# Kernel tuning notes

Hardware: AMD Instinct MI355X
Metric: run time of the kernel (lower is better)

The kernel has to match this reference:

```python
import jax
import jax.numpy as jnp
from jax import lax

D_MODEL = 1024
BATCH = 16
SEQ = 2048
DEPTH = 4

GRID_W = 64
CTX_LEN = 256
QBLK = 128
ROPE_THETA = 10000.0
EPS = 1e-6
NEG = -1e30
DH = 64
N_BRANCH = 4
BR_WIDTH = 8 * DH
H_A = 8
Q_LORA = 256
KV_LORA = 128
NOPE_A = 64
ROPE_A = 32
V_A = 64
H_B = 8
KV_B = 2
WINDOW = 128
H_C = 8
KH_MAX = 8
KW = 16
H_D = 8
KV_D = 2
D_FF = 256 * (-(-8 * D_MODEL // (3 * 256)))
MOD_CHUNKS = 6

IN_SPLITS = (
    ('a_cq', Q_LORA), ('a_ckv', KV_LORA), ('a_kr', ROPE_A),
    ('b_q', H_B * DH), ('b_k', KV_B * DH), ('b_v', KV_B * DH),
    ('c_q', H_C * DH), ('c_k', H_C * DH), ('c_v', H_C * DH),
    ('d_q', H_D * DH), ('d_k', KV_D * DH), ('d_v', KV_D * DH),
    ('gate', N_BRANCH * D_MODEL),
)
IN_COLS = sum(w for _, w in IN_SPLITS)


def rmsnorm(x, g):
    xf = x.astype(jnp.float32)
    y = xf * lax.rsqrt(jnp.mean(xf * xf, axis=-1, keepdims=True) + EPS)
    return (y * g.astype(jnp.float32)).astype(x.dtype)


def split_cols(p):
    out = {}
    off = 0
    for name, w in IN_SPLITS:
        out[name] = p[..., off:off + w]
        off += w
    return out


def heads(t, h):
    return t.reshape(t.shape[0], t.shape[1], h, t.shape[-1] // h)


def rope_1d(x, pos):
    d = x.shape[-1]
    inv = ROPE_THETA ** (-jnp.arange(d // 2, dtype=jnp.float32) * 2.0 / d)
    ang = pos.astype(jnp.float32)[:, None] * inv[None, :]
    cos = jnp.cos(ang)[:, None, :]
    sin = jnp.sin(ang)[:, None, :]
    xf = x.astype(jnp.float32)
    x1, x2 = xf[..., :d // 2], xf[..., d // 2:]
    return jnp.concatenate([x1 * cos - x2 * sin, x2 * cos + x1 * sin], axis=-1).astype(x.dtype)


def axial_rope(x, rows_pos, cols_pos):
    h = x.shape[-1] // 2
    return jnp.concatenate([rope_1d(x[..., :h], rows_pos), rope_1d(x[..., h:], cols_pos)], axis=-1)


def attend_dense(q, k, v, scale, sink=None):
    B, Tq, Hkv, G, dk = q.shape
    nb = Tq // QBLK
    qb = jnp.moveaxis(q.reshape(B, nb, QBLK, Hkv, G, dk), 1, 0)

    def block(qi):
        s = jnp.einsum('bqhgd,bkhd->bhgqk', qi, k, preferred_element_type=jnp.float32) * scale
        if sink is not None:
            sk = jnp.broadcast_to(sink.astype(jnp.float32)[None, :, :, None, None], s.shape[:-1] + (1,))
            p = jax.nn.softmax(jnp.concatenate([s, sk], axis=-1), axis=-1)[..., :-1]
        else:
            p = jax.nn.softmax(s, axis=-1)
        return jnp.einsum('bhgqk,bkhd->bqhgd', p.astype(v.dtype), v)

    o = lax.map(block, qb)
    return jnp.moveaxis(o, 0, 1).reshape(B, Tq, Hkv * G * v.shape[-1])


def attend_window(q, k, v, ck, cv, sink, scale):
    B, T, Hkv, G, d = q.shape
    L = ck.shape[1]
    nb = T // QBLK
    pad = ((0, 0), (QBLK, QBLK), (0, 0), (0, 0))

    def band(t):
        tp = jnp.pad(t, pad).reshape(B, nb + 2, QBLK, Hkv, t.shape[-1])
        tb = jnp.concatenate([tp[:, :-2], tp[:, 1:-1], tp[:, 2:]], axis=2)
        return jnp.moveaxis(tb, 1, 0)

    kb, vb = band(k), band(v)
    qb = jnp.moveaxis(q.reshape(B, nb, QBLK, Hkv, G, d), 1, 0)
    qi = jnp.arange(QBLK)[:, None] + QBLK
    kj = jnp.arange(3 * QBLK)[None, :]
    near = jnp.abs(qi - kj) <= WINDOW
    nloc = 3 * QBLK

    def block(args):
        n, qn, kn, vn = args
        kabs = n * QBLK - QBLK + kj
        valid = near & (kabs >= 0) & (kabs < T)
        s_loc = jnp.einsum('bqhgd,bkhd->bhgqk', qn, kn, preferred_element_type=jnp.float32) * scale
        s_loc = jnp.where(valid, s_loc, NEG)
        s_ctx = jnp.einsum('bqhgd,bkhd->bhgqk', qn, ck, preferred_element_type=jnp.float32) * scale
        s_snk = jnp.broadcast_to(sink.astype(jnp.float32)[None, :, :, None, None], s_loc.shape[:-1] + (1,))
        p = jax.nn.softmax(jnp.concatenate([s_loc, s_ctx, s_snk], axis=-1), axis=-1)
        p_loc = p[..., :nloc].astype(v.dtype)
        p_ctx = p[..., nloc:nloc + L].astype(v.dtype)
        return jnp.einsum('bhgqk,bkhd->bqhgd', p_loc, vn) + jnp.einsum('bhgqk,bkhd->bqhgd', p_ctx, cv)

    o = lax.map(block, (jnp.arange(nb), qb, kb, vb))
    return jnp.moveaxis(o, 0, 1).reshape(B, T, Hkv * G * d)


def attend_neighbourhood(q, k, v, ck, cv, rpb, scale):
    B, T, H, d = q.shape
    rows = T // GRID_W
    kh = min(KH_MAX, rows)
    nk = kh * GRID_W
    kg = k.reshape(B, rows, GRID_W, H, d)
    vg = v.reshape(B, rows, GRID_W, H, d)
    qg = jnp.moveaxis(q.reshape(B, rows, GRID_W, H, d), 1, 0)
    qc = jnp.arange(GRID_W)
    c0 = jnp.clip(qc - KW // 2, 0, GRID_W - KW)
    kc = jnp.arange(nk) % GRID_W
    kr_off = jnp.arange(nk) // GRID_W
    col_ok = (kc[None, :] >= c0[:, None]) & (kc[None, :] < c0[:, None] + KW)
    dc_idx = jnp.clip(kc[None, :] - qc[:, None], -(KW - 1), KW - 1) + (KW - 1)
    L = ck.shape[1]

    def row(args):
        r, qr = args
        r0 = jnp.clip(r - kh // 2, 0, rows - kh)
        kr = lax.dynamic_slice_in_dim(kg, r0, kh, axis=1).reshape(B, nk, H, d)
        vr = lax.dynamic_slice_in_dim(vg, r0, kh, axis=1).reshape(B, nk, H, d)
        dr_idx = jnp.clip(r0 + kr_off - r, -(KH_MAX - 1), KH_MAX - 1) + (KH_MAX - 1)
        bias = rpb[:, dr_idx[None, :], dc_idx].astype(jnp.float32)
        s_loc = jnp.einsum('bqhd,bkhd->bhqk', qr, kr, preferred_element_type=jnp.float32) * scale + bias
        s_loc = jnp.where(col_ok, s_loc, NEG)
        s_ctx = jnp.einsum('bqhd,bkhd->bhqk', qr, ck, preferred_element_type=jnp.float32) * scale
        p = jax.nn.softmax(jnp.concatenate([s_loc, s_ctx], axis=-1), axis=-1)
        p_loc = p[..., :nk].astype(v.dtype)
        p_ctx = p[..., nk:nk + L].astype(v.dtype)
        return jnp.einsum('bhqk,bkhd->bqhd', p_loc, vr) + jnp.einsum('bhqk,bkhd->bqhd', p_ctx, cv)

    o = lax.map(row, (jnp.arange(rows), qg))
    return jnp.moveaxis(o, 0, 1).reshape(B, T, H * d)


def gated_merge(gate_pre, branches, w_branch, w_out):
    o = jnp.stack(branches, axis=2)
    up = jnp.einsum('btnw,nwd->btnd', o, w_branch)
    g = jax.nn.sigmoid(gate_pre.reshape(up.shape))
    return jnp.sum(g * up, axis=2) @ w_out


def swiglu(u, w1, w2):
    a, b = jnp.split(u @ w1, 2, axis=-1)
    return (jax.nn.silu(a) * b) @ w2


def token_mixers(ux, uc, rows_pos, cols_pos, ctx_out, w_in, g_a_q, g_a_kv, w_a_uq, w_a_ukv,
                 sink_b, rpb_c, g_d_q, g_d_k, w_branch, w_out):
    B, T, _ = ux.shape
    L = uc.shape[1]
    px = split_cols(ux @ w_in)
    pc = split_cols(uc @ w_in)
    rope = lambda t: axial_rope(t, rows_pos, cols_pos)
    g_b = H_B // KV_B
    g_d = H_D // KV_D
    s_a = (NOPE_A + ROPE_A) ** -0.5
    s_h = DH ** -0.5

    def mla_q(p):
        return heads(rmsnorm(p['a_cq'], g_a_q) @ w_a_uq, H_A)

    def mla_kv(p, rotate):
        kv = heads(rmsnorm(p['a_ckv'], g_a_kv) @ w_a_ukv, H_A)
        kr = p['a_kr'][:, :, None, :]
        if rotate:
            kr = rope(kr)
        k = jnp.concatenate([kv[..., :NOPE_A], jnp.broadcast_to(kr, kv.shape[:-1] + (ROPE_A,))], axis=-1)
        return k, kv[..., NOPE_A:]

    qa = mla_q(px)
    qa = jnp.concatenate([qa[..., :NOPE_A], rope(qa[..., NOPE_A:])], axis=-1)
    ka, va = mla_kv(px, True)
    kca, vca = mla_kv(pc, False)
    oa = attend_dense(qa[:, :, :, None], jnp.concatenate([ka, kca], axis=1),
                      jnp.concatenate([va, vca], axis=1), s_a)

    qb = rope(heads(px['b_q'], H_B)).reshape(B, T, KV_B, g_b, DH)
    kb = rope(heads(px['b_k'], KV_B))
    vb = heads(px['b_v'], KV_B)
    kcb = heads(pc['b_k'], KV_B)
    vcb = heads(pc['b_v'], KV_B)
    sink = sink_b.reshape(KV_B, g_b)
    ob = attend_window(qb, kb, vb, kcb, vcb, sink, s_h)

    kcc = heads(pc['c_k'], H_C)
    vcc = heads(pc['c_v'], H_C)
    oc = attend_neighbourhood(heads(px['c_q'], H_C), heads(px['c_k'], H_C), heads(px['c_v'], H_C),
                              kcc, vcc, rpb_c, s_h)

    qd = rope(rmsnorm(heads(px['d_q'], H_D), g_d_q)).reshape(B, T, KV_D, g_d, DH)
    kd = rope(rmsnorm(heads(px['d_k'], KV_D), g_d_k))
    vd = heads(px['d_v'], KV_D)
    kcd = rmsnorm(heads(pc['d_k'], KV_D), g_d_k)
    vcd = heads(pc['d_v'], KV_D)
    od = attend_dense(qd, jnp.concatenate([kd, kcd], axis=1), jnp.concatenate([vd, vcd], axis=1), s_h)

    yx = gated_merge(px['gate'], (oa, ob, oc, od), w_branch, w_out)
    if not ctx_out:
        return yx, None

    oca = attend_dense(mla_q(pc)[:, :, :, None], kca, vca, s_a)
    ocb = attend_dense(heads(pc['b_q'], H_B).reshape(B, L, KV_B, g_b, DH), kcb, vcb, s_h, sink)
    occ = attend_dense(heads(pc['c_q'], H_C)[:, :, :, None], kcc, vcc, s_h)
    ocd = attend_dense(rmsnorm(heads(pc['d_q'], H_D), g_d_q).reshape(B, L, KV_D, g_d, DH), kcd, vcd, s_h)
    yc = gated_merge(pc['gate'], (oca, ocb, occ, ocd), w_branch, w_out)
    return yx, yc


def setup_inputs(seed: int = 0) -> dict:
    key = jax.random.key(seed)
    ks = jax.random.split(key, 23)
    f32 = jnp.float32

    def nrm(k, shape, std):
        return jax.random.normal(k, shape, f32) * std

    def gain(k, n):
        return 1.0 + 0.05 * jax.random.normal(k, (DEPTH, n), f32)

    L = DEPTH
    return {
        'x': nrm(ks[0], (BATCH, SEQ, D_MODEL), 1.0),
        'c': nrm(ks[1], (BATCH, D_MODEL), 1.0),
        'ctx': nrm(ks[2], (BATCH, CTX_LEN, D_MODEL), 1.0),
        'c_ctx': nrm(ks[3], (D_MODEL,), 1.0),
        'w_mod': nrm(ks[4], (L, D_MODEL, MOD_CHUNKS * D_MODEL), 0.5 * D_MODEL ** -0.5),
        'b_mod': nrm(ks[5], (L, MOD_CHUNKS * D_MODEL), 0.02),
        'g_pre_mix': gain(ks[6], D_MODEL),
        'g_post_mix': gain(ks[7], D_MODEL),
        'g_pre_ffn': gain(ks[8], D_MODEL),
        'g_post_ffn': gain(ks[9], D_MODEL),
        'w_in': nrm(ks[10], (L, D_MODEL, IN_COLS), D_MODEL ** -0.5),
        'g_a_q': gain(ks[11], Q_LORA),
        'g_a_kv': gain(ks[12], KV_LORA),
        'w_a_uq': nrm(ks[13], (L, Q_LORA, H_A * (NOPE_A + ROPE_A)), Q_LORA ** -0.5),
        'w_a_ukv': nrm(ks[14], (L, KV_LORA, H_A * (NOPE_A + V_A)), KV_LORA ** -0.5),
        'sink_b': nrm(ks[15], (L, H_B), 0.5),
        'rpb_c': nrm(ks[16], (L, H_C, 2 * KH_MAX - 1, 2 * KW - 1), 0.2),
        'g_d_q': gain(ks[17], DH),
        'g_d_k': gain(ks[18], DH),
        'w_branch': nrm(ks[19], (L, N_BRANCH, BR_WIDTH, D_MODEL), BR_WIDTH ** -0.5),
        'w_out': nrm(ks[20], (L, D_MODEL, D_MODEL), D_MODEL ** -0.5),
        'w_ffn_in': nrm(ks[21], (L, D_MODEL, 2 * D_FF), D_MODEL ** -0.5),
        'w_ffn_out': nrm(ks[22], (L, D_FF, D_MODEL), D_FF ** -0.5),
    }
# ... rest of the reference not shown
```

## Files before the change

kernel.hip:

```cpp
#include <hip/hip_runtime.h>
#include <hip/hip_cooperative_groups.h>
#include <cstdio>
#include <cstdint>
namespace cg = cooperative_groups;

typedef unsigned short bf16_t;
typedef short bf16x8 __attribute__((ext_vector_type(8)));
typedef short bf16x4 __attribute__((ext_vector_type(4)));
typedef float f32x4 __attribute__((ext_vector_type(4)));
typedef float f32x2 __attribute__((ext_vector_type(2)));
typedef unsigned u32x2 __attribute__((ext_vector_type(2)));
typedef unsigned u32x4 __attribute__((ext_vector_type(4)));
#define DEV __device__ __forceinline__

constexpr int DM = 1024, NBATCH = 16, SEQ = 2048, CTX = 256, DEPTH = 4;
constexpr int NCH = 2, BPC = NBATCH / NCH, LAT_C = BPC * SEQ, CTX_C = BPC * CTX, MC = LAT_C + CTX_C, MTOT = MC * NCH;
constexpr int INC = 7584, NPROJ = 3584, NWIN = 7680, PJLD = 2816, DFF = 2816, VTROWS = 1280;
constexpr float LOG2E = 1.4426950408889634f;
constexpr int LST = 72;
constexpr int TILE_E = 128 * LST;
constexpr int SMEM_BYTES = 4 * TILE_E * 2 + 1024;

struct P {
    const float *x, *c, *ctx, *c_ctx, *w_mod, *b_mod, *g_pre_mix, *g_post_mix, *g_pre_ffn, *g_post_ffn, *w_in, *g_a_q, *g_a_kv,
        *w_a_uq, *w_a_ukv, *sink_b, *rpb_c, *g_d_q, *g_d_k, *w_branch, *w_out, *w_ffn_in, *w_ffn_out;
    float* out;
    bf16_t *WinT, *WuqT, *WukvT, *WbrT, *WoutT, *Wf1T, *Wf2T;
    float* mod; f32x2 *rt16, *rt8; float* hc;
    bf16_t *U, *YC, *PJ, *QA, *KN, *VT, *O, *MB, *ACT;
    unsigned char* G;
    unsigned* barw;
};

typedef __bf16 bf16v2 __attribute__((ext_vector_type(2)));
DEV unsigned pk_bf16(float lo, float hi) { bf16v2 v = __builtin_convertvector((f32x2){lo, hi}, bf16v2); return __builtin_bit_cast(unsigned, v); }
DEV float bf2f(unsigned short v) { return __uint_as_float(((unsigned)v) << 16); }
DEV void store4(bf16_t* p, f32x4 v) { u32x2 w; w.x = pk_bf16(v[0], v[1]); w.y = pk_bf16(v[2], v[3]); *(u32x2*)p = w; }
DEV void store8x2(bf16_t* g0, f32x4 v0, f32x4 v1, int fq) {
    unsigned ax = pk_bf16(v0[0], v0[1]), ay = pk_bf16(v0[2], v0[3]), bx = pk_bf16(v1[0], v1[1]), by = pk_bf16(v1[2], v1[3]);
    auto rx = __builtin_amdgcn_permlane16_swap(ax, bx, false, false);
    auto ry = __builtin_amdgcn_permlane16_swap(ay, by, false, false);
    u32x4 w; w.x = rx[0]; w.y = ry[0]; w.z = rx[1]; w.w = ry[1];
    *(u32x4*)(g0 + (fq & 1) * 16 + (fq >> 1) * 8) = w;
}
DEV float fexp2(float x) { return __builtin_amdgcn_exp2f(x); }
DEV float frcp(float x) { return __builtin_amdgcn_rcpf(x); }
DEV float wave_sum(float v) {
    v += __shfl_xor(v, 1); v += __shfl_xor(v, 2); v += __shfl_xor(v, 4); v += __shfl_xor(v, 8); v += __shfl_xor(v, 16); v += __shfl_xor(v, 32); return v;
}
DEV int ltid() { int t = threadIdx.x & 255; asm volatile("" : "+v"(t)); return t; }
DEV int uni(int v) { return __builtin_amdgcn_readfirstlane(v); }
DEV float xmax16(float x) { auto r = __builtin_amdgcn_permlane16_swap(__float_as_uint(x), __float_as_uint(x), false, false); return fmaxf(__uint_as_float(r[0]), __uint_as_float(r[1])); }
DEV float xmax32(float x) { auto r = __builtin_amdgcn_permlane32_swap(__float_as_uint(x), __float_as_uint(x), false, false); return fmaxf(__uint_as_float(r[0]), __uint_as_float(r[1])); }
DEV float xadd16(float x) { auto r = __builtin_amdgcn_permlane16_swap(__float_as_uint(x), __float_as_uint(x), false, false); return __uint_as_float(r[0]) + __uint_as_float(r[1]); }
DEV float xadd32(float x) { auto r = __builtin_amdgcn_permlane32_swap(__float_as_uint(x), __float_as_uint(x), false, false); return __uint_as_float(r[0]) + __uint_as_float(r[1]); }
DEV f32x4 mfma16(bf16x8 a, bf16x8 b, f32x4 c) { return __builtin_amdgcn_mfma_f32_16x16x32_bf16(a, b, c, 0, 0, 0); }

template <int NFT, bool SWAP>
DEV void gemm_mainloop(const bf16_t* __restrict__ A, int lda, const bf16_t* __restrict__ Bt, int ldb, int K, f32x4 (&acc)[NFT][4], bf16_t* sm) {
    const int tid = ltid(), lane = tid & 63, wid = uni(tid >> 6), wm = wid & 1, wn = wid >> 1, fr = lane & 15, fq = lane >> 4;
    unsigned char* sA = (unsigned char*)sm; unsigned char* sB = sA + 2 * 16384;
    const int lrow = tid >> 3, lc8 = (tid & 7) * 8;
    const int wofs = lrow * 128 + (((tid & 7) ^ (lrow & 7)) << 4);
    const bf16_t* ga = A + (size_t)lrow * lda + lc8;
    const bf16_t* gb = Bt + (size_t)lrow * ldb + lc8;
    u32x4 ra[4], rb[NFT];
#pragma unroll
    for (int ft = 0; ft < NFT; ++ft)
#pragma unroll
        for (int tt = 0; tt < 4; ++tt) acc[ft][tt] = (f32x4){0.f, 0.f, 0.f, 0.f};
#pragma unroll
    for (int i = 0; i < 4; ++i) ra[i] = *(const u32x4*)(ga + (size_t)(i * 32) * lda);
#pragma unroll
    for (int i = 0; i < NFT; ++i) rb[i] = *(const u32x4*)(gb + (size_t)(i * 32) * ldb);
#pragma unroll
    for (int i = 0; i < 4; ++i) *(u32x4*)(sA + wofs + i * 4096) = ra[i];
#pragma unroll
    for (int i = 0; i < NFT; ++i) *(u32x4*)(sB + wofs + i * 4096) = rb[i];
    const int nk = K >> 6;
    if (nk > 1) {
#pragma unroll
        for (int i = 0; i < 4; ++i) ra[i] = *(const u32x4*)(ga + (size_t)(i * 32) * lda + 64);
#pragma unroll
        for (int i = 0; i < NFT; ++i) rb[i] = *(const u32x4*)(gb + (size_t)(i * 32) * ldb + 64);
    }
    __syncthreads();
    const int rofs0 = ((0 + fq) ^ (fr & 7)) << 4, rofs1 = ((4 + fq) ^ (fr & 7)) << 4;
    for (int kt = 0; kt < nk; ++kt) {
        const int cur = kt & 1;
        if (kt + 1 < nk) {
            const int nx = cur ^ 1;
#pragma unroll
            for (int i = 0; i < 4; ++i) *(u32x4*)(sA + nx * 16384 + wofs + i * 4096) = ra[i];
#pragma unroll
            for (int i = 0; i < NFT; ++i) *(u32x4*)(sB + nx * 16384 + wofs + i * 4096) = rb[i];
        }
        if (kt + 2 < nk) {
            const int ko = (kt + 2) * 64;
#pragma unroll
            for (int i = 0; i < 4; ++i) ra[i] = *(const u32x4*)(ga + (size_t)(i * 32) * lda + ko);
#pragma unroll
            for (int i = 0; i < NFT; ++i) rb[i] = *(const u32x4*)(gb + (size_t)(i * 32) * ldb + ko);
        }
        __builtin_amdgcn_sched_barrier(0);
        const unsigned char* cA = sA + cur * 16384 + (wm * 64 + fr) * 128;
        const unsigned char* cB = sB + cur * 16384 + (wn * NFT * 16 + fr) * 128;
#pragma unroll
        for (int ks = 0; ks < 2; ++ks) {
            const int ro = ks ? rofs1 : rofs0;
            bf16x8 af[4], wf[NFT];
#pragma unroll
            for (int tt = 0; tt < 4; ++tt) af[tt] = *(const bf16x8*)(cA + tt * 2048 + ro);
#pragma unroll
            for (int ft = 0; ft < NFT; ++ft) wf[ft] = *(const bf16x8*)(cB + ft * 2048 + ro);
#pragma unroll
            for (int ft = 0; ft < NFT; ++ft)
#pragma unroll
                for (int tt = 0; tt < 4; ++tt) acc[ft][tt] = SWAP ? mfma16(af[tt], wf[ft], acc[ft][tt]) : mfma16(wf[ft], af[tt], acc[ft][tt]);
        }
        __syncthreads();
    }
}

DEV bool tile_xcd(int q, int x, int nM, int nN, int& m, int& n) {
    const int j = q >> 5, w = q & 31;
    const int pp = (((j >> 1) * 8 + x) << 1) + (j & 1);
    const int npn = nN >> 2;
    if (pp >= (nM >> 3) * npn) return false;
    const int pm = pp / npn, pn = pp - pm * npn;
    m = pm * 8 + (w & 7); n = pn * 4 + (w >> 3);
    return true;
}
#define TILE_LOOP(nM, nN) const int x_ = bid & 7, spx_ = G >> 3; int mt, nt; for (int q_ = bid >> 3; tile_xcd(q_, x_, nM, nN, mt, nt); q_ += spx_)

DEV int srccol(int mapid, int n) {
    switch (mapid) {
    case 0:
        if (n < 2816 || n >= 3584) { const int rho = n & 255; n = (n & ~255) + ((rho >> 5) & 3) * 64 + (rho >> 7) * 32 + (rho & 31); }
        if (n < 384) return n;
        if (n < 896) return n - 384 + 416;
        if (n < 1024) return n - 896 + 928;
        if (n < 1536) return n - 1024 + 1184;
        if (n < 2048) return n - 1536 + 1696;
        if (n < 2560) return n - 2048 + 2720;
        if (n < 2688) return n - 2560 + 3232;
        if (n < 2720) return n - 2688 + 384;
        if (n < 2816) return -1;
        if (n < 2944) return n - 2816 + 1056;
        if (n < 3456) return n - 2944 + 2208;
        if (n < 3584) return n - 3456 + 3360;
        return n - 3584 + 3488;
    case 1: if (n < 512) return (n >> 6) * 96 + (n & 63); { const int q = n - 512; return (q >> 5) * 96 + 64 + (q & 31); }
    case 2: if (n < 512) return (n >> 6) * 128 + (n & 63); { const int q = n - 512; return (q >> 6) * 128 + 64 + (q & 63); }
    case 4: { const int pn = n >> 8, s = (n >> 7) & 1, wc = (n >> 5) & 3, nn = (n >> 4) & 1, f = n & 15; return s * DFF + pn * 128 + wc * 32 + nn * 16 + f; }
    case 5: { const int rho = n & 255; return (n & ~255) + ((rho >> 5) & 3) * 64 + (rho >> 7) * 32 + (rho & 31); }
    default: return n;
    }
}
DEV void conv_tile(const float* __restrict__ src, int lds_, int K, bf16_t* __restrict__ dst, int n0, int k0, int mapid, const float* rowscale, float* st) {
    const int tid = ltid();
    {
        const int n = tid & 63, kk = tid >> 6; const int sc_ = srccol(mapid, n0 + n);
#pragma unroll
        for (int i = 0; i < 16; ++i) {
            const int k = kk * 16 + i;
            float v = sc_ >= 0 ? src[(size_t)(k0 + k) * lds_ + sc_] : 0.f;
            if (rowscale) v *= rowscale[k0 + k];
            st[k * 65 + n] = v;
        }
    }
    __syncthreads();
    {
        const int n = tid >> 2, kq = tid & 3; u32x4 w0, w1;
        const float* s = st + (kq * 16) * 65 + n;
        w0.x = pk_bf16(s[0 * 65], s[1 * 65]); w0.y = pk_bf16(s[2 * 65], s[3 * 65]); w0.z = pk_bf16(s[4 * 65], s[5 * 65]); w0.w = pk_bf16(s[6 * 65], s[7 * 65]);
        w1.x = pk_bf16(s[8 * 65], s[9 * 65]); w1.y = pk_bf16(s[10 * 65], s[11 * 65]); w1.z = pk_bf16(s[12 * 65], s[13 * 65]); w1.w = pk_bf16(s[14 * 65], s[15 * 65]);
        bf16_t* d = dst + (size_t)(n0 + n) * K + k0 + kq * 16;
        *(u32x4*)d = w0; *(u32x4*)(d + 8) = w1;
    }
    __syncthreads();
}
constexpr int CONV_TILES = 4880;
DEV void conv_job(const P& p, int layer, int t, float* st) {
    if (t < 1920) { conv_tile(p.w_in + (size_t)layer * DM * INC, INC, 1024, p.WinT, (t >> 4) * 64, (t & 15) * 64, 0, nullptr, st); return; }
    t -= 1920;
    if (t < 48) { conv_tile(p.w_a_uq + (size_t)layer * 256 * 768, 768, 256, p.WuqT, (t >> 2) * 64, (t & 3) * 64, 1, p.g_a_q + layer * 256, st); return; }
    t -= 48;
    if (t < 32) { conv_tile(p.w_a_ukv + (size_t)layer * 128 * 1024, 1024, 128, p.WukvT, (t >> 1) * 64, (t & 1) * 64, 2, p.g_a_kv + layer * 128, st); return; }
    t -= 32;
    if (t < 512) { conv_tile(p.w_branch + (size_t)layer * 4 * 512 * 1024, 1024, 2048, p.WbrT, (t >> 5) * 64, (t & 31) * 64, 5, nullptr, st); return; }
    t -= 512;
    if (t < 256) { conv_tile(p.w_out + (size_t)layer * 1024 * 1024, 1024, 1024, p.WoutT, (t >> 4) * 64, (t & 15) * 64, 5, nullptr, st); return; }
    t -= 256;
    if (t < 1408) { conv_tile(p.w_ffn_in + (size_t)layer * 1024 * 2 * DFF, 2 * DFF, 1024, p.Wf1T, (t >> 4) * 64, (t & 15) * 64, 4, nullptr, st); return; }
    t -= 1408;
    { const int nt = t / 44, kt = t - nt * 44; conv_tile(p.w_ffn_out + (size_t)layer * DFF * 1024, 1024, DFF, p.Wf2T, nt * 64, kt * 64, 5, nullptr, st); }
}

DEV void mod_item(const P& p, int item, unsigned char* smraw) {
    const int tid = ltid(), lane = tid & 63, wid = uni(tid >> 6);
    float* sc = (float*)smraw;
    const int l = item / 96, cgp = item - l * 96;
    for (int i = tid; i < 17 * 1024; i += 256) {
        const int r = i >> 10, k = i & 1023; const float v = r < 16 ? p.c[r * 1024 + k] : p.c_ctx[k];
        sc[i] = v * frcp(1.f + fexp2(-v * LOG2E));
    }
    __syncthreads();
    float acc[17];
#pragma unroll
    for (int r = 0; r < 17; ++r) acc[r] = 0.f;
    const float* w = p.w_mod + ((size_t)l * 1024 + wid * 256) * 6144 + cgp * 64 + lane;
    for (int k = 0; k < 256; k += 4) {
        const float w0 = w[(size_t)k * 6144], w1 = w[(size_t)(k + 1) * 6144], w2 = w[(size_t)(k + 2) * 6144], w3 = w[(size_t)(k + 3) * 6144];
#pragma unroll
        for (int r = 0; r < 17; ++r) { const f32x4 s = *(const f32x4*)(sc + r * 1024 + wid * 256 + k); acc[r] += s[0] * w0 + s[1] * w1 + s[2] * w2 + s[3] * w3; }
    }
    __syncthreads();
    float* red = (float*)smraw;
#pragma unroll
    for (int r = 0; r < 17; ++r) red[(wid * 17 + r) * 64 + lane] = acc[r];
    __syncthreads();
    for (int i = tid; i < 17 * 64; i += 256) {
        const int r = i >> 6, ci = i & 63;
        const float v = red[(0 * 17 + r) * 64 + ci] + red[(1 * 17 + r) * 64 + ci] + red[(2 * 17 + r) * 64 + ci] + red[(3 * 17 + r) * 64 + ci] + p.b_mod[l * 6144 + cgp * 64 + ci];
        p.mod[((size_t)l * 17 + r) * 6144 + cgp * 64 + ci] = v;
    }
    __syncthreads();
}

DEV void r_phase(const P& p, int mode, int layer, int vb, int VG, int g_lo, int g_hi, bool skipctx = false) {
    const int tid_ = ltid(), lane = tid_ & 63, wid = uni(tid_ >> 6);
    const int nw = VG * 4;
    for (int g = g_lo + vb * 4 + wid; g < g_hi; g += nw) {
        const int ch = g / MC, local = g - ch * MC;
        if (skipctx && local >= LAT_C) continue;
        const float* hin; float* hout; const float* mod;
        if (local < LAT_C) {
            const int idx = ch * LAT_C + local; const int b = idx >> 11;
            hin = (mode == 0 ? p.x : p.out) + (size_t)idx * 1024; hout = p.out + (size_t)idx * 1024; mod = p.mod + ((size_t)layer * 17 + b) * 6144;
        } else {
            const int idx = ch * CTX_C + local - LAT_C;
            hin = (mode == 0 ? p.ctx : p.hc) + (size_t)idx * 1024; hout = p.hc + (size_t)idx * 1024; mod = p.mod + ((size_t)layer * 17 + 16) * 6144;
        }
        f32x4 h[4];
#pragma unroll
        for (int i = 0; i < 2; ++i)
#pragma unroll
            for (int k = 0; k < 2; ++k) h[2 * i + k] = *(const f32x4*)(hin + i * 512 + lane * 8 + 4 * k);
        if (mode != 0) {
            f32x4 y[4]; float ss = 0.f;
            const bf16_t* yp = (mode == 1 ? p.YC + (size_t)local * 1024 : p.U + (size_t)g * 1024);
#pragma unroll
            for (int i = 0; i < 2; ++i) {
                const u32x4 w = *(const u32x4*)(yp + i * 512 + lane * 8);
                y[2 * i] = (f32x4){__uint_as_float(w.x << 16), __uint_as_float(w.x & 0xffff0000u), __uint_as_float(w.y << 16), __uint_as_float(w.y & 0xffff0000u)};
                y[2 * i + 1] = (f32x4){__uint_as_float(w.z << 16), __uint_as_float(w.z & 0xffff0000u), __uint_as_float(w.w << 16), __uint_as_float(w.w & 0xffff0000u)};
            }
#pragma unroll
            for (int i = 0; i < 4; ++i) ss += y[i][0] * y[i][0] + y[i][1] * y[i][1] + y[i][2] * y[i][2] + y[i][3] * y[i][3];
            ss = wave_sum(ss);
            const float rs = rsqrtf(ss * (1.f / 1024.f) + 1e-6f);
            const float* gp = (mode == 1 ? p.g_post_mix : p.g_post_ffn) + layer * 1024;
            const float* ga = mod + (mode == 1 ? 2048 : 5120);
#pragma unroll
            for (int i = 0; i < 2; ++i)
#pragma unroll
                for (int k = 0; k < 2; ++k) {
                    const int e = i * 512 + lane * 8 + 4 * k;
                    const f32x4 gg = *(const f32x4*)(gp + e), aa = *(const f32x4*)(ga + e);
                    h[2 * i + k] = h[2 * i + k] + aa * (y[2 * i + k] * rs * gg);
                }
        }
#pragma unroll
        for (int i = 0; i < 2; ++i)
#pragma unroll
            for (int k = 0; k < 2; ++k) *(f32x4*)(hout + i * 512 + lane * 8 + 4 * k) = h[2 * i + k];
        const int nl = (mode == 2) ? layer + 1 : layer;
        if (nl < DEPTH) {
            float ss = 0.f;
#pragma unroll
            for (int i = 0; i < 4; ++i) ss += h[i][0] * h[i][0] + h[i][1] * h[i][1] + h[i][2] * h[i][2] + h[i][3] * h[i][3];
            ss = wave_sum(ss);
            const float rs = rsqrtf(ss * (1.f / 1024.f) + 1e-6f);
            const float* gpre = (mode == 1 ? p.g_pre_ffn : p.g_pre_mix) + nl * 1024;
            const float* modn = (mode == 2) ? mod + 17 * 6144 : mod;
            const float* sh = modn + (mode == 1 ? 3072 : 0);
            const float* sc = modn + (mode == 1 ? 4096 : 1024);
#pragma unroll
            for (int i = 0; i < 2; ++i) {
                f32x4 u[2];
#pragma unroll
                for (int k = 0; k < 2; ++k) {
                    const int e = i * 512 + lane * 8 + 4 * k;
                    const f32x4 gg = *(const f32x4*)(gpre + e), s1 = *(const f32x4*)(sc + e), s0 = *(const f32x4*)(sh + e);
                    u[k] = h[2 * i + k] * rs * gg * (s1 + 1.f) + s0;
                }
                u32x4 w; w.x = pk_bf16(u[0][0], u[0][1]); w.y = pk_bf16(u[0][2], u[0][3]); w.z = pk_bf16(u[1][0], u[1][1]); w.w = pk_bf16(u[1][2], u[1][3]);
                *(u32x4*)(p.U + (size_t)g * 1024 + i * 512 + lane * 8) = w;
            }
        }
    }
}

DEV void gemm1_row(f32x4 (&v)[4], int row, int slab, bool lat, const P& p, int layer, int fq) {
    const bool hnorm = (slab >= 2048 && slab < 2688);
    const bool rope64 = lat && ((slab >= 384 && slab < 1024) || hnorm);
    const bool isq = (slab >= 384 && slab < 896) || (slab >= 1024 && slab < 1536) || (slab >= 2048 && slab < 2560);
    const float sc = isq ? 0.125f * LOG2E : 1.f;
    const bool kr = (slab == 2688);
    const int tok = row & 2047; const int pr = tok >> 6, pc = tok & 63;
    if (hnorm) {
        float ss = 0.f;
#pragma unroll
        for (int ft = 0; ft < 4; ++ft) ss += v[ft][0] * v[ft][0] + v[ft][1] * v[ft][1] + v[ft][2] * v[ft][2] + v[ft][3] * v[ft][3];
        ss += __shfl_xor(ss, 16); ss += __shfl_xor(ss, 32);
        const float rs = rsqrtf(ss * (1.f / 64.f) + 1e-6f);
        const float* g = (slab < 2560 ? p.g_d_q : p.g_d_k) + layer * 64;
#pragma unroll
        for (int ft = 0; ft < 4; ++ft) { const f32x4 gg = *(const f32x4*)(g + ft * 16 + fq * 4); v[ft] = v[ft] * rs * gg; }
    }
    if (rope64) {
#pragma unroll
        for (int j = 0; j < 4; ++j) {
            const int i = fq * 4 + j;
            f32x2 cs = p.rt16[pr * 16 + i]; float a = v[0][j], b = v[1][j];
            v[0][j] = a * cs[0] - b * cs[1]; v[1][j] = b * cs[0] + a * cs[1];
            cs = p.rt16[pc * 16 + i]; a = v[2][j]; b = v[3][j];
            v[2][j] = a * cs[0] - b * cs[1]; v[3][j] = b * cs[0] + a * cs[1];
        }
    }
    if (kr && lat) {
#pragma unroll
        for (int ft = 0; ft < 2; ++ft) {
            const int pos = ft == 0 ? pr : pc;
#pragma unroll
            for (int j = 0; j < 4; ++j) {
                const int i = (fq & 1) * 4 + j; const f32x2 cs = p.rt8[pos * 8 + i];
                const float xv = v[ft][j]; const float o = __shfl_xor(xv, 32);
                v[ft][j] = fq < 2 ? xv * cs[0] - o * cs[1] : xv * cs[0] + o * cs[1];
            }
        }
    }
    bf16_t* dst = p.PJ + (size_t)row * PJLD + slab;
    store8x2(dst, v[0] * sc, v[1] * sc, fq);
    if (!kr) store8x2(dst + 32, v[2] * sc, v[3] * sc, fq);
}
DEV void stage2_tile(const P& p, int mt, int j, unsigned char* smraw) {
    bf16_t* sm = (bf16_t*)smraw; float* s_rs = (float*)(smraw + 73728);
    const int tid = ltid(), lane = tid & 63, wid = uni(tid >> 6), wm = wid & 1, wn = wid >> 1, fr = lane & 15, fq = lane >> 4;
    const int m0 = mt * 128; const bool isq = j < 6; const bool lat = m0 < LAT_C;
    const int K = isq ? 256 : 128; const int acol = isq ? 0 : 256;
    {
        const int r = tid >> 1, hf = tid & 1; const int n = K >> 1;
        const bf16_t* src = p.PJ + (size_t)(m0 + r) * PJLD + acol + hf * n; float ss = 0.f;
        for (int i = 0; i < n; i += 8) {
            const u32x4 w = *(const u32x4*)(src + i);
#pragma unroll
            for (int q = 0; q < 4; ++q) { const float a = __uint_as_float(w[q] << 16), b = __uint_as_float(w[q] & 0xffff0000u); ss += a * a + b * b; }
        }
        ss += __shfl_xor(ss, 1);
        if (hf == 0) s_rs[r] = rsqrtf(ss / (float)K + 1e-6f);
    }
    __syncthreads();
    f32x4 acc[4][4];
    const bf16_t* A = p.PJ + (size_t)m0 * PJLD + acol;
    if (isq) {
        const int n0 = j * 128;
        gemm_mainloop<4, false>(A, PJLD, p.WuqT + (size_t)n0 * 256, 256, 256, acc, sm);
        const int slab = n0 + wn * 64; const float qs = 0.10206207261596577f * LOG2E;
#pragma unroll
        for (int tt = 0; tt < 4; ++tt) {
            const int lr = wm * 64 + tt * 16 + fr; const int row = m0 + lr; const float rs = s_rs[lr] * qs;
            const int tok = row & 2047; const int pr = tok >> 6, pc = tok & 63;
            f32x4 v[4] = {acc[0][tt], acc[1][tt], acc[2][tt], acc[3][tt]};
            if (slab >= 512 && lat) {
#pragma unroll
                for (int ft = 0; ft < 4; ++ft) {
                    const int pos = (ft & 1) == 0 ? pr : pc;
#pragma unroll
                    for (int jj = 0; jj < 4; ++jj) {
                        const int i = (fq & 1) * 4 + jj; const f32x2 cs = p.rt8[pos * 8 + i];
                        const float xv = v[ft][jj]; const float o = __shfl_xor(xv, 32);
                        v[ft][jj] = fq < 2 ? xv * cs[0] - o * cs[1] : xv * cs[0] + o * cs[1];
                    }
                }
            }
            bf16_t* dst = p.QA + (size_t)row * 768 + slab;
            store8x2(dst, v[0] * rs, v[1] * rs, fq); store8x2(dst + 32, v[2] * rs, v[3] * rs, fq);
        }
    } else {
        const int n0 = (j - 6) * 128;
        if (n0 < 512) {
            gemm_mainloop<4, false>(A, PJLD, p.WukvT + (size_t)n0 * 128, 128, 128, acc, sm);
#pragma unroll
            for (int tt = 0; tt < 4; ++tt) {
                const int lr = wm * 64 + tt * 16 + fr; const float rs = s_rs[lr];
                bf16_t* dst = p.KN + (size_t)(m0 + lr) * 512 + n0 + wn * 64;
                store8x2(dst, acc[0][tt] * rs, acc[1][tt] * rs, fq); store8x2(dst + 32, acc[2][tt] * rs, acc[3][tt] * rs, fq);
            }
        } else {
            gemm_mainloop<4, true>(A, PJLD, p.WukvT + (size_t)n0 * 128, 128, 128, acc, sm);
            const int vrow0 = 768 + (n0 - 512) + wn * 64;
#pragma unroll
            for (int t2 = 0; t2 < 2; ++t2) {
                const int lr = wm * 64 + t2 * 32 + fq * 4;
                const f32x4 rs0 = *(const f32x4*)(s_rs + lr), rs1 = *(const f32x4*)(s_rs + lr + 16);
                const int lp = wm * 64 + t2 * 32 + fq * 8;
#pragma unroll
                for (int ft = 0; ft < 4; ++ft) {
                    const f32x4 a = acc[ft][2 * t2] * rs0, b = acc[ft][2 * t2 + 1] * rs1;
                    u32x4 w; w.x = pk_bf16(a[0], a[1]); w.y = pk_bf16(a[2], a[3]); w.z = pk_bf16(b[0], b[1]); w.w = pk_bf16(b[2], b[3]);
                    *(u32x4*)(p.VT + (size_t)(vrow0 + ft * 16 + fr) * MC + m0 + lp) = w;
                }
            }
        }
    }
    __syncthreads();
}

template <int MODE>
DEV void attn_item(const P& p, int layer, int item, bool ctxq, unsigned char* smraw) {
    constexpr bool GQA = (MODE == 1 || MODE == 3);
    constexpr int DQK = (MODE == 0) ? 96 : 64, NKS = DQK / 32;
    constexpr int KRB = (MODE == 0) ? 256 : 128, KM = (MODE == 0) ? 15 : 7;
    constexpr int KT_B = 64 * KRB, VT_B = 64 * 128;
    unsigned char* Ks = smraw; unsigned char* Vs = smraw + 32768; float* bias_s = (float*)(smraw + 49152);
    const int tid = ltid(), lane = tid & 63, wid = uni(tid >> 6), fr = lane & 15, fq = lane >> 4;
    const int nqt = ctxq ? (GQA ? 8 : 2) : (GQA ? 64 : 16);
    const int nh = GQA ? 2 : 8;
    const int qt = item % nqt, hh = (item / nqt) % nh, lb = item / (nqt * nh);
    const int head = GQA ? hh * 4 + wid : hh;
    const int tok0 = GQA ? qt * 32 : qt * 128 + wid * 32;
    const int qrow0 = (ctxq ? LAT_C + lb * CTX : lb * SEQ) + tok0;
    bf16x8 qf[2][NKS];
#pragma unroll
    for (int q = 0; q < 2; ++q) {
        const int row = qrow0 + q * 16 + fr;
        if (MODE == 0) {
            qf[q][0] = *(const bf16x8*)(p.QA + (size_t)row * 768 + head * 64 + fq * 8);
            qf[q][1] = *(const bf16x8*)(p.QA + (size_t)row * 768 + head * 64 + 32 + fq * 8);
            qf[q][NKS - 1] = *(const bf16x8*)(p.QA + (size_t)row * 768 + 512 + head * 32 + fq * 8);
        } else {
            const int qoff = MODE == 1 ? 384 : (MODE == 2 ? 1024 : 2048);
#pragma unroll
            for (int ks = 0; ks < NKS; ++ks) qf[q][ks] = *(const bf16x8*)(p.PJ + (size_t)row * PJLD + qoff + head * 64 + ks * 32 + fq * 8);
        }
    }
    const int koff = MODE == 1 ? 896 + hh * 64 : (MODE == 2 ? 1536 + hh * 64 : 2560 + hh * 64);
    const int vrow0 = MODE == 0 ? 768 + hh * 64 : (MODE == 1 ? hh * 64 : (MODE == 2 ? 128 + hh * 64 : 640 + hh * 64));
    int ktlo = 0, nlat = 0;
    if (!ctxq) {
        if (MODE == 0 || MODE == 3) { ktlo = 0; nlat = 32; }
        else if (MODE == 1) { const int q0 = qt * 32; const int lo = max(0, q0 - 128), hi = min(SEQ - 1, q0 + 159); ktlo = lo >> 6; nlat = (hi >> 6) - ktlo + 1; }
        else { const int r0a = min(max(2 * qt - 4, 0), 24), r0b = min(max(2 * qt + 1 - 4, 0), 24); ktlo = r0a; nlat = r0b + 8 - r0a; }
    }
    const int nt = 4 + nlat;
    const int ntf = ctxq ? 4 : ((MODE == 0 || MODE == 3) ? 36 : (MODE == 1 ? 9 : 13));
    if (MODE == 2 && !ctxq) { for (int i = tid; i < 465; i += 256) bias_s[i] = p.rpb_c[(layer * 8 + hh) * 465 + i] * LOG2E; }

    u32x4 rk[NKS], rv[2];
    auto tile_krow = [&](int it) { it = min(it, nt - 1); return it < 4 ? LAT_C + lb * CTX + it * 64 : lb * SEQ + (ktlo + it - 4) * 64; };
    auto gload = [&](int it) {
        const int krow = tile_krow(it);
#pragma unroll
        for (int i = 0; i < NKS; ++i) {
            const int id = tid + i * 256;
            if (MODE == 0) {
                const int key = id / 12, c = id - key * 12;
                const bf16_t* src = c < 8 ? p.KN + (size_t)(krow + key) * 512 + hh * 64 + c * 8 : p.PJ + (size_t)(krow + key) * PJLD + 2688 + (c - 8) * 8;
                rk[i] = *(const u32x4*)src;
            } else {
                const int key = id >> 3, c = id & 7;
                rk[i] = *(const u32x4*)(p.PJ + (size_t)(krow + key) * PJLD + koff + c * 8);
            }
        }
#pragma unroll
        for (int i = 0; i < 2; ++i) { const int id = tid + i * 256; const int dv = id >> 3, c = id & 7; rv[i] = *(const u32x4*)(p.VT + (size_t)(vrow0 + dv) * MC + krow + c * 8); }
    };
    auto lstore = [&](int buf) {
#pragma unroll
        for (int i = 0; i < NKS; ++i) {
            const int id = tid + i * 256; int key, c;
            if (MODE == 0) { key = id / 12; c = id - key * 12; } else { key = id >> 3; c = id & 7; }
            *(u32x4*)(Ks + buf * KT_B + key * KRB + ((c ^ (key & KM)) << 4)) = rk[i];
// ... 434 lines not shown
__device__ __forceinline__ void xcd_barrier_complete(unsigned* bar, unsigned x, unsigned& nloc, unsigned& nx) {
    const unsigned G = gridDim.x * gridDim.y * gridDim.z;
    unsigned sum, cnt, mine, sp = 0u;
    for (;;) {
        sum = 0u; cnt = 0u; mine = 0u;
#pragma unroll
        for (unsigned j = 0; j < 16; ++j) { const unsigned c = xb_ld(&bar[XB_XCNT(j)]); sum += c; cnt += (c > 0u) ? 1u : 0u; mine = (j == x) ? c : mine; }
        if (sum == G) break;
        __builtin_amdgcn_s_sleep(1);
        if ((++sp & 255u) == 0u) { if (xb_ld(&bar[XB_TMO])) break; if (sp > XB_SPIN_CAP) { atomicAdd(&bar[XB_TMO], 1u); break; } }
    }
    nloc = mine > 0u ? mine : 1u; nx = cnt > 0u ? cnt : 1u;
}

__device__ __forceinline__ void xcd_barrier(const XcdBarrier& b) {
    asm volatile("s_waitcnt vmcnt(0)" ::: "memory");
    __syncthreads();
    if (threadIdx.x == 0) {
        unsigned* bar = b.bar;
        __builtin_amdgcn_s_waitcnt(0);
        unsigned nloc = b.st[0], nx = b.st[1];
        if (nloc == 0u) { xcd_barrier_complete(bar, b.x, nloc, nx); b.st[0] = nloc; b.st[1] = nx; }
        const unsigned old = xb_add(&bar[XB_XSUB(b.x)], 1u);
        const unsigned gen = old / nloc;
        if (old + 1u == (gen + 1u) * nloc) {
            __builtin_amdgcn_fence(__ATOMIC_RELEASE, "agent");
            asm volatile("s_waitcnt vmcnt(0)" ::: "memory");
            const unsigned og = xb_add(&bar[XB_TOP], 1u);
            const unsigned tg = og / nx;
            if (og + 1u == (tg + 1u) * nx) xb_add(&bar[XB_TOPGEN], 1u);
            else XB_SPIN(xb_ld(&bar[XB_TOPGEN]) == tg, bar);
            __builtin_amdgcn_fence(__ATOMIC_ACQUIRE, "agent");
            xb_add(&bar[XB_XGEN(b.x)], 1u);
            asm volatile("s_waitcnt vmcnt(0)" ::: "memory");
        } else {
            XB_SPIN(xb_ld(&bar[XB_XGEN(b.x)]) == gen, bar);
            __builtin_amdgcn_fence(__ATOMIC_ACQUIRE, "agent");
            asm volatile("s_waitcnt vmcnt(0)" ::: "memory");
        }
    }
    __syncthreads();
}

typedef const __attribute__((address_space(4))) P* PP;
#define FRESH_P PP q_ = pp0; asm volatile("" : "+s"(q_)); const P& p = *(const P*)q_;
#define FRESH_BG int bidL = bid, GL = G; asm volatile("" : "+s"(bidL), "+s"(GL));
constexpr int DYN_LDS = 2 * SMEM_BYTES + 64;
__global__ void __launch_bounds__(512, 2) mega(P pv_) {
    cg::grid_group grid = cg::this_grid();
    PP pp0 = (PP)__builtin_amdgcn_kernarg_segment_ptr();
    extern __shared__ __attribute__((aligned(16))) unsigned char lds_dyn[];
    const int half = __builtin_amdgcn_readfirstlane((int)threadIdx.x >> 8);
    unsigned char* smraw = lds_dyn + half * SMEM_BYTES;
    bf16_t* sm = (bf16_t*)smraw;
    PG8_LAS unsigned char* ldsL = (PG8_LAS unsigned char*)lds_dyn;
    const int bid = blockIdx.x, G = gridDim.x, vb = bid * 2 + half, VG = G * 2, tid = threadIdx.x & 255;
    {
        FRESH_P
        volatile LAS unsigned* xst = (volatile LAS unsigned*)(ldsL + 2 * SMEM_BYTES);
        if (threadIdx.x == 0) { xst[0] = 0u; xst[1] = 0u; }
        __syncthreads();
        const XcdBarrier xb0 = xcd_barrier_post(p.barw, xst);
        if (threadIdx.x == 0) xst[2] = xb0.x;
        __syncthreads();
    }
#define GBAR() do { FRESH_P XcdBarrier b_; b_.bar = p.barw; b_.st = (volatile LAS unsigned*)(ldsL + 2 * SMEM_BYTES); b_.x = b_.st[2]; xcd_barrier(b_); } while (0)

    { FRESH_P
    for (int i = vb * 256 + tid; i < 64 * 16 + 64 * 8; i += VG * 256) {
        if (i < 1024) { const int pos = i >> 4, k = i & 15; const float inv = fexp2(-(float)k * (13.287712379549449f / 16.f)); const float a = (float)pos * inv; p.rt16[i] = (f32x2){__cosf(a), __sinf(a)}; }
        else { const int q = i - 1024; const int pos = q >> 3, k = q & 7; const float inv = fexp2(-(float)k * (13.287712379549449f / 8.f)); const float a = (float)pos * inv; p.rt8[q] = (f32x2){__cosf(a), __sinf(a)}; }
    }
    for (int t = vb; t < 384 + CONV_TILES; t += VG) { if (t < 384) mod_item(p, t, smraw); else conv_job(p, 0, t - 384, (float*)smraw); }
    }
    GBAR();
    { FRESH_P r_phase(p, 0, 0, vb, VG, 0, MTOT); }
    GBAR();

    for (int layer = 0; layer < DEPTH; ++layer) {
        const bool lastL = (layer == DEPTH - 1);
        for (int ch = 0; ch < NCH; ++ch) {
            { FRESH_P FRESH_BG
              const bf16_t* A = p.U + (size_t)ch * MC * 1024;
              { pg8::Gemm g{A, p.WinT, MC, 2816, 1024}; XSched S{11, 792, GL, bidL}; EpiGemm1 E{&p, layer};
                pg8::gemm_phase<EpiGemm1, XSched, true, true, false>(ldsL, g, S, E); }
              { pg8::Gemm g{A, p.WinT + (size_t)2816 * 1024, MC, 768, 1024}; XSched S{3, 216, GL, (bidL + GL - (792 % GL)) % GL}; EpiVT E{p.VT};
                pg8::gemm_phase<EpiVT, XSched, true, true, true>(ldsL, g, S, E); }
              { pg8::Gemm g{A, p.WinT + (size_t)NPROJ * 1024, MC, 4096, 1024}; XSched S{16, lastL ? 1024 : 1152, GL, (bidL + GL - (1008 % GL)) % GL}; EpiGate E{(u32x4*)p.G};
                pg8::gemm_phase<EpiGate, XSched, true, true, false>(ldsL, g, S, E); }
            }
            GBAR();
            { FRESH_P for (int t = vb; t < (lastL ? 4064 : 4448); t += VG) {
                if (t < 1024) attn_item<2>(p, layer, t, false, smraw);
                else if (t < 2048) attn_item<1>(p, layer, t - 1024, false, smraw);
                else if (t < 4064) { const int q = t - 2048; stage2_tile(p, q / 14, q % 14, smraw); }
                else if (t < 4192) attn_item<1>(p, layer, t - 4064, true, smraw);
                else if (t < 4320) attn_item<2>(p, layer, t - 4192, true, smraw);
                else attn_item<3>(p, layer, t - 4320, true, smraw);
            } }
            GBAR();
            { FRESH_P for (int t = vb; t < (lastL ? 2048 : 2176); t += VG) {
                if (t < 1024) attn_item<0>(p, layer, t, false, smraw);
                else if (t < 2048) attn_item<3>(p, layer, t - 1024, false, smraw);
                else attn_item<0>(p, layer, t - 2048, true, smraw);
            } }
            GBAR();
            { FRESH_P FRESH_BG pg8::Gemm g{p.O, p.WbrT, MC, 1024, 2048}; XSched S{4, lastL ? 256 : 288, GL, bidL}; EpiMerge E{p.MB, (const u32x4*)p.G};
              pg8::gemm_phase<EpiMerge, XSched, true, true, false>(ldsL, g, S, E); }
            GBAR();
            { FRESH_P FRESH_BG pg8::Gemm g{p.MB, p.WoutT, MC, 1024, 1024}; XSched S{4, lastL ? 256 : 288, GL, bidL}; EpiStoreT E{p.YC, 1024, 0};
              pg8::gemm_phase<EpiStoreT, XSched, true, true, false>(ldsL, g, S, E); }
            GBAR();
            { FRESH_P r_phase(p, 1, layer, vb, VG, ch * MC, ch * MC + (lastL ? LAT_C : MC)); }
            if (ch + 1 == NCH) GBAR();
        }
        { FRESH_P FRESH_BG pg8::Gemm g{p.U, p.Wf1T, MTOT, 2 * DFF, 1024}; XSched S{22, lastL ? 2816 : 3168, GL, bidL, lastL ? 1 : 0}; EpiSwiglu E{p.ACT};
          pg8::gemm_phase<EpiSwiglu, XSched, true, true, false>(ldsL, g, S, E); }
        GBAR();
        { FRESH_P FRESH_BG pg8::Gemm g{p.ACT, p.Wf2T, MTOT, 1024, DFF}; XSched S{4, lastL ? 512 : 576, GL, bidL, lastL ? 1 : 0}; EpiStoreT E{p.U, 1024, 0};
          pg8::gemm_phase<EpiStoreT, XSched, true, true, false>(ldsL, g, S, E); }
        GBAR();
        { FRESH_P r_phase(p, 2, layer, vb, VG, 0, MTOT, lastL);
          if (layer + 1 < DEPTH) { for (int t = vb; t < CONV_TILES; t += VG) conv_job(p, layer + 1, t, (float*)smraw); } }
        GBAR();
    }
}

extern "C" void kernel_launch(void* const* d_in, const int* in_sizes, int n_in, void* d_out, int out_size, void* d_ws, size_t ws_size, hipStream_t stream) {
    static int grid_blocks = 0;
    if (!grid_blocks) {
        int dev = 0, cus = 0, per_cu = 0;
        (void)hipGetDevice(&dev);
        (void)hipDeviceGetAttribute(&cus, hipDeviceAttributeMultiprocessorCount, dev);
        if (hipFuncSetAttribute((const void*)mega, hipFuncAttributeMaxDynamicSharedMemorySize, DYN_LDS) != hipSuccess) fprintf(stderr, "hipFuncSetAttribute failed\n");
        (void)hipOccupancyMaxActiveBlocksPerMultiprocessor(&per_cu, mega, 512, DYN_LDS);
        grid_blocks = cus;
    }
    P p{};
    const float** f = (const float**)&p;
    for (int i = 0; i < 23; ++i) f[i] = (const float*)d_in[i];
    p.out = (float*)d_out;
    unsigned char* w = (unsigned char*)d_ws; size_t off = 0;
    auto take = [&](size_t bytes) { void* r = w + off; off += (bytes + 255) & ~(size_t)255; return r; };
    p.WinT = (bf16_t*)take((size_t)NWIN * 1024 * 2);
    p.WuqT = (bf16_t*)take((size_t)768 * 256 * 2);
    p.WukvT = (bf16_t*)take((size_t)1024 * 128 * 2);
    p.WbrT = (bf16_t*)take((size_t)4 * 1024 * 512 * 2);
    p.WoutT = (bf16_t*)take((size_t)1024 * 1024 * 2);
    p.Wf1T = (bf16_t*)take((size_t)2 * DFF * 1024 * 2);
    p.Wf2T = (bf16_t*)take((size_t)1024 * DFF * 2);
    p.mod = (float*)take((size_t)DEPTH * 17 * 6144 * 4);
    p.rt16 = (f32x2*)take(64 * 16 * 8);
    p.rt8 = (f32x2*)take(64 * 8 * 8);
    p.hc = (float*)take((size_t)NBATCH * CTX * 1024 * 4);
    p.U = (bf16_t*)take((size_t)MTOT * 1024 * 2);
    p.G = (unsigned char*)take((size_t)MC * 4096);
    p.barw = (unsigned*)take((size_t)XCD_BAR_WORDS * 4);
    unsigned char* R = (unsigned char*)take(0);
    p.PJ = (bf16_t*)take((size_t)MC * PJLD * 2);
    p.QA = (bf16_t*)take((size_t)MC * 768 * 2);
    p.KN = (bf16_t*)take((size_t)MC * 512 * 2);
    p.VT = (bf16_t*)take((size_t)VTROWS * MC * 2);
    p.O = (bf16_t*)take((size_t)MC * 2048 * 2);
    p.YC = p.O;
    p.MB = p.PJ;
    p.ACT = (bf16_t*)R;
    if (off > ws_size) { fprintf(stderr, "workspace too small: need %zu have %zu\n", off, ws_size); return; }
    (void)hipMemsetAsync(p.barw, 0, (size_t)XCD_BAR_WORDS * 4, stream);
    void* args[] = {&p};
    hipError_t e = hipLaunchCooperativeKernel((void*)mega, dim3(grid_blocks), dim3(512), args, DYN_LDS, stream);
    if (e != hipSuccess) fprintf(stderr, "cooperative launch failed: %s (grid %d)\n", hipGetErrorString(e), grid_blocks);
}
```

Before: 10.29 ms.

## Double-buffer transposed bf16 weights and overlap next-layer conversion with merge GEMM

```diff
diff --git a/kernel.hip b/kernel.hip
--- a/kernel.hip
+++ b/kernel.hip
@@ -30,9 +30,11 @@
     bf16_t *U, *YC, *PJ, *QA, *KN, *VT, *O, *MB, *ACT;
     unsigned char* G;
     unsigned* barw;
+    size_t wset;
 };
 
 typedef __bf16 bf16v2 __attribute__((ext_vector_type(2)));
+#define WL(ptr, layer) ((ptr) + (size_t)((layer) & 1) * p.wset)
 DEV unsigned pk_bf16(float lo, float hi) { bf16v2 v = __builtin_convertvector((f32x2){lo, hi}, bf16v2); return __builtin_bit_cast(unsigned, v); }
 DEV float bf2f(unsigned short v) { return __uint_as_float(((unsigned)v) << 16); }
 DEV void store4(bf16_t* p, f32x4 v) { u32x2 w; w.x = pk_bf16(v[0], v[1]); w.y = pk_bf16(v[2], v[3]); *(u32x2*)p = w; }
@@ -182,19 +184,19 @@
 }
 constexpr int CONV_TILES = 4880;
 DEV void conv_job(const P& p, int layer, int t, float* st) {
-    if (t < 1920) { conv_tile(p.w_in + (size_t)layer * DM * INC, INC, 1024, p.WinT, (t >> 4) * 64, (t & 15) * 64, 0, nullptr, st); return; }
+    if (t < 1920) { conv_tile(p.w_in + (size_t)layer * DM * INC, INC, 1024, WL(p.WinT, layer), (t >> 4) * 64, (t & 15) * 64, 0, nullptr, st); return; }
     t -= 1920;
-    if (t < 48) { conv_tile(p.w_a_uq + (size_t)layer * 256 * 768, 768, 256, p.WuqT, (t >> 2) * 64, (t & 3) * 64, 1, p.g_a_q + layer * 256, st); return; }
+    if (t < 48) { conv_tile(p.w_a_uq + (size_t)layer * 256 * 768, 768, 256, WL(p.WuqT, layer), (t >> 2) * 64, (t & 3) * 64, 1, p.g_a_q + layer * 256, st); return; }
     t -= 48;
-    if (t < 32) { conv_tile(p.w_a_ukv + (size_t)layer * 128 * 1024, 1024, 128, p.WukvT, (t >> 1) * 64, (t & 1) * 64, 2, p.g_a_kv + layer * 128, st); return; }
+    if (t < 32) { conv_tile(p.w_a_ukv + (size_t)layer * 128 * 1024, 1024, 128, WL(p.WukvT, layer), (t >> 1) * 64, (t & 1) * 64, 2, p.g_a_kv + layer * 128, st); return; }
     t -= 32;
-    if (t < 512) { conv_tile(p.w_branch + (size_t)layer * 4 * 512 * 1024, 1024, 2048, p.WbrT, (t >> 5) * 64, (t & 31) * 64, 5, nullptr, st); return; }
+    if (t < 512) { conv_tile(p.w_branch + (size_t)layer * 4 * 512 * 1024, 1024, 2048, WL(p.WbrT, layer), (t >> 5) * 64, (t & 31) * 64, 5, nullptr, st); return; }
     t -= 512;
-    if (t < 256) { conv_tile(p.w_out + (size_t)layer * 1024 * 1024, 1024, 1024, p.WoutT, (t >> 4) * 64, (t & 15) * 64, 5, nullptr, st); return; }
+    if (t < 256) { conv_tile(p.w_out + (size_t)layer * 1024 * 1024, 1024, 1024, WL(p.WoutT, layer), (t >> 4) * 64, (t & 15) * 64, 5, nullptr, st); return; }
     t -= 256;
-    if (t < 1408) { conv_tile(p.w_ffn_in + (size_t)layer * 1024 * 2 * DFF, 2 * DFF, 1024, p.Wf1T, (t >> 4) * 64, (t & 15) * 64, 4, nullptr, st); return; }
+    if (t < 1408) { conv_tile(p.w_ffn_in + (size_t)layer * 1024 * 2 * DFF, 2 * DFF, 1024, WL(p.Wf1T, layer), (t >> 4) * 64, (t & 15) * 64, 4, nullptr, st); return; }
     t -= 1408;
-    { const int nt = t / 44, kt = t - nt * 44; conv_tile(p.w_ffn_out + (size_t)layer * DFF * 1024, 1024, DFF, p.Wf2T, nt * 64, kt * 64, 5, nullptr, st); }
+    { const int nt = t / 44, kt = t - nt * 44; conv_tile(p.w_ffn_out + (size_t)layer * DFF * 1024, 1024, DFF, WL(p.Wf2T, layer), nt * 64, kt * 64, 5, nullptr, st); }
 }
 
 DEV void mod_item(const P& p, int item, unsigned char* smraw) {
@@ -345,7 +347,7 @@
     store8x2(dst, v[0] * sc, v[1] * sc, fq);
     if (!kr) store8x2(dst + 32, v[2] * sc, v[3] * sc, fq);
 }
-DEV void stage2_tile(const P& p, int mt, int j, unsigned char* smraw) {
+DEV void stage2_tile(const P& p, int layer, int mt, int j, unsigned char* smraw) {
     bf16_t* sm = (bf16_t*)smraw; float* s_rs = (float*)(smraw + 73728);
     const int tid = ltid(), lane = tid & 63, wid = uni(tid >> 6), wm = wid & 1, wn = wid >> 1, fr = lane & 15, fq = lane >> 4;
     const int m0 = mt * 128; const bool isq = j < 6; const bool lat = m0 < LAT_C;
@@ -366,7 +368,7 @@
     const bf16_t* A = p.PJ + (size_t)m0 * PJLD + acol;
     if (isq) {
         const int n0 = j * 128;
-        gemm_mainloop<4, false>(A, PJLD, p.WuqT + (size_t)n0 * 256, 256, 256, acc, sm);
+        gemm_mainloop<4, false>(A, PJLD, WL(p.WuqT, layer) + (size_t)n0 * 256, 256, 256, acc, sm);
         const int slab = n0 + wn * 64; const float qs = 0.10206207261596577f * LOG2E;
 #pragma unroll
         for (int tt = 0; tt < 4; ++tt) {
@@ -391,7 +393,7 @@
     } else {
         const int n0 = (j - 6) * 128;
         if (n0 < 512) {
-            gemm_mainloop<4, false>(A, PJLD, p.WukvT + (size_t)n0 * 128, 128, 128, acc, sm);
+            gemm_mainloop<4, false>(A, PJLD, WL(p.WukvT, layer) + (size_t)n0 * 128, 128, 128, acc, sm);
 #pragma unroll
             for (int tt = 0; tt < 4; ++tt) {
                 const int lr = wm * 64 + tt * 16 + fr; const float rs = s_rs[lr];
@@ -399,7 +401,7 @@
                 store8x2(dst, acc[0][tt] * rs, acc[1][tt] * rs, fq); store8x2(dst + 32, acc[2][tt] * rs, acc[3][tt] * rs, fq);
             }
         } else {
-            gemm_mainloop<4, true>(A, PJLD, p.WukvT + (size_t)n0 * 128, 128, 128, acc, sm);
+            gemm_mainloop<4, true>(A, PJLD, WL(p.WukvT, layer) + (size_t)n0 * 128, 128, 128, acc, sm);
             const int vrow0 = 768 + (n0 - 512) + wn * 64;
 #pragma unroll
             for (int t2 = 0; t2 < 2; ++t2) {
@@ -1000,18 +1002,18 @@
         for (int ch = 0; ch < NCH; ++ch) {
             { FRESH_P FRESH_BG
               const bf16_t* A = p.U + (size_t)ch * MC * 1024;
-              { pg8::Gemm g{A, p.WinT, MC, 2816, 1024}; XSched S{11, 792, GL, bidL}; EpiGemm1 E{&p, layer};
+              { pg8::Gemm g{A, WL(p.WinT, layer), MC, 2816, 1024}; XSched S{11, 792, GL, bidL}; EpiGemm1 E{&p, layer};
                 pg8::gemm_phase<EpiGemm1, XSched, true, true, false>(ldsL, g, S, E); }
-              { pg8::Gemm g{A, p.WinT + (size_t)2816 * 1024, MC, 768, 1024}; XSched S{3, 216, GL, (bidL + GL - (792 % GL)) % GL}; EpiVT E{p.VT};
+              { pg8::Gemm g{A, WL(p.WinT, layer) + (size_t)2816 * 1024, MC, 768, 1024}; XSched S{3, 216, GL, (bidL + GL - (792 % GL)) % GL}; EpiVT E{p.VT};
                 pg8::gemm_phase<EpiVT, XSched, true, true, true>(ldsL, g, S, E); }
-              { pg8::Gemm g{A, p.WinT + (size_t)NPROJ * 1024, MC, 4096, 1024}; XSched S{16, lastL ? 1024 : 1152, GL, (bidL + GL - (1008 % GL)) % GL}; EpiGate E{(u32x4*)p.G};
+              { pg8::Gemm g{A, WL(p.WinT, layer) + (size_t)NPROJ * 1024, MC, 4096, 1024}; XSched S{16, lastL ? 1024 : 1152, GL, (bidL + GL - (1008 % GL)) % GL}; EpiGate E{(u32x4*)p.G};
                 pg8::gemm_phase<EpiGate, XSched, true, true, false>(ldsL, g, S, E); }
             }
             GBAR();
             { FRESH_P for (int t = vb; t < (lastL ? 4064 : 4448); t += VG) {
                 if (t < 1024) attn_item<2>(p, layer, t, false, smraw);
                 else if (t < 2048) attn_item<1>(p, layer, t - 1024, false, smraw);
-                else if (t < 4064) { const int q = t - 2048; stage2_tile(p, q / 14, q % 14, smraw); }
+                else if (t < 4064) { const int q = t - 2048; stage2_tile(p, layer, q / 14, q % 14, smraw); }
                 else if (t < 4192) attn_item<1>(p, layer, t - 4064, true, smraw);
                 else if (t < 4320) attn_item<2>(p, layer, t - 4192, true, smraw);
                 else attn_item<3>(p, layer, t - 4320, true, smraw);
@@ -1023,23 +1025,23 @@
                 else attn_item<0>(p, layer, t - 2048, true, smraw);
             } }
             GBAR();
-            { FRESH_P FRESH_BG pg8::Gemm g{p.O, p.WbrT, MC, 1024, 2048}; XSched S{4, lastL ? 256 : 288, GL, bidL}; EpiMerge E{p.MB, (const u32x4*)p.G};
-              pg8::gemm_phase<EpiMerge, XSched, true, true, false>(ldsL, g, S, E); }
+            { FRESH_P FRESH_BG pg8::Gemm g{p.O, WL(p.WbrT, layer), MC, 1024, 2048}; XSched S{4, lastL ? 256 : 288, GL, bidL}; EpiMerge E{p.MB, (const u32x4*)p.G};
+              pg8::gemm_phase<EpiMerge, XSched, true, true, false>(ldsL, g, S, E);
+              if (!lastL && ch + 1 == NCH) { const int cb = G > 64 ? 32 : 0; if (bid >= cb) for (int q = bid - cb; 2 * q + 1 < CONV_TILES; q += G - cb) conv_job(p, layer + 1, 2 * q + half, (float*)smraw); } }
             GBAR();
-            { FRESH_P FRESH_BG pg8::Gemm g{p.MB, p.WoutT, MC, 1024, 1024}; XSched S{4, lastL ? 256 : 288, GL, bidL}; EpiStoreT E{p.YC, 1024, 0};
+            { FRESH_P FRESH_BG pg8::Gemm g{p.MB, WL(p.WoutT, layer), MC, 1024, 1024}; XSched S{4, lastL ? 256 : 288, GL, bidL}; EpiStoreT E{p.YC, 1024, 0};
               pg8::gemm_phase<EpiStoreT, XSched, true, true, false>(ldsL, g, S, E); }
             GBAR();
             { FRESH_P r_phase(p, 1, layer, vb, VG, ch * MC, ch * MC + (lastL ? LAT_C : MC)); }
             if (ch + 1 == NCH) GBAR();
         }
-        { FRESH_P FRESH_BG pg8::Gemm g{p.U, p.Wf1T, MTOT, 2 * DFF, 1024}; XSched S{22, lastL ? 2816 : 3168, GL, bidL, lastL ? 1 : 0}; EpiSwiglu E{p.ACT};
+        { FRESH_P FRESH_BG pg8::Gemm g{p.U, WL(p.Wf1T, layer), MTOT, 2 * DFF, 1024}; XSched S{22, lastL ? 2816 : 3168, GL, bidL, lastL ? 1 : 0}; EpiSwiglu E{p.ACT};
           pg8::gemm_phase<EpiSwiglu, XSched, true, true, false>(ldsL, g, S, E); }
         GBAR();
-        { FRESH_P FRESH_BG pg8::Gemm g{p.ACT, p.Wf2T, MTOT, 1024, DFF}; XSched S{4, lastL ? 512 : 576, GL, bidL, lastL ? 1 : 0}; EpiStoreT E{p.U, 1024, 0};
+        { FRESH_P FRESH_BG pg8::Gemm g{p.ACT, WL(p.Wf2T, layer), MTOT, 1024, DFF}; XSched S{4, lastL ? 512 : 576, GL, bidL, lastL ? 1 : 0}; EpiStoreT E{p.U, 1024, 0};
           pg8::gemm_phase<EpiStoreT, XSched, true, true, false>(ldsL, g, S, E); }
         GBAR();
-        { FRESH_P r_phase(p, 2, layer, vb, VG, 0, MTOT, lastL);
-          if (layer + 1 < DEPTH) { for (int t = vb; t < CONV_TILES; t += VG) conv_job(p, layer + 1, t, (float*)smraw); } }
+        { FRESH_P r_phase(p, 2, layer, vb, VG, 0, MTOT, lastL); }
         GBAR();
     }
 }
@@ -1067,6 +1069,8 @@
     p.WoutT = (bf16_t*)take((size_t)1024 * 1024 * 2);
     p.Wf1T = (bf16_t*)take((size_t)2 * DFF * 1024 * 2);
     p.Wf2T = (bf16_t*)take((size_t)1024 * DFF * 2);
+    p.wset = (size_t)((unsigned char*)take(0) - (unsigned char*)p.WinT) / 2;
+    (void)take((size_t)p.wset * 2);
     p.mod = (float*)take((size_t)DEPTH * 17 * 6144 * 4);
     p.rt16 = (f32x2*)take(64 * 16 * 8);
     p.rt8 = (f32x2*)take(64 * 8 * 8);
```

After: 10.20 ms. No clear change (-0.9%).
